# Optimization experiments

Measured on AMD Instinct MI355X. Metric: run time of the kernel, lower is better.

## Reference

```python
"""Two-layer interleaved hybrid decoder trunk (causal).

Layer 0 uses token mixer A (causal multi-scale pooling, PoolFormer style),
layer 1 uses token mixer B (MoBA block-sparse attention with learned block
choice, QK-norm and rotary). Every layer is a single pre-RMSNorm sub-layer whose
input projection also yields a SiLU gate path (Mamba-block style widening) that
multiplies the mixer output before the output projection.

Inputs:  x (BATCH, SEQ, D_MODEL) float32 plus per-layer weights.
Output:  (BATCH, SEQ, D_MODEL) float32 residual stream after DEPTH layers.
"""
import jax, jax.numpy as jnp
from jax import lax

D_MODEL = 1024
BATCH = 2
SEQ = 8192
DEPTH = 2

EXPAND = 2
D_INNER = EXPAND * D_MODEL
POOL_WINDOWS = (2, 4, 8, 16)
N_POOL_GROUPS = len(POOL_WINDOWS)
POOL_GROUP_DIM = D_INNER // N_POOL_GROUPS
HEAD_DIM = 128
N_HEADS = D_INNER // HEAD_DIM
MOBA_BLOCK = 256
MOBA_TOPK = 3
Q_CHUNK = 16
ROPE_THETA = 10000.0
EPS = 1e-6


def rms_norm(x, g):
    xf = x.astype(jnp.float32)
    y = xf * lax.rsqrt(jnp.mean(xf * xf, axis=-1, keepdims=True) + EPS)
    return (y * g.astype(jnp.float32)).astype(x.dtype)


def rope(x):
    S = x.shape[2]
    inv = ROPE_THETA ** (-jnp.arange(0, HEAD_DIM, 2, dtype=jnp.float32) / HEAD_DIM)
    ang = jnp.arange(S, dtype=jnp.float32)[:, None] * inv[None, :]
    cos, sin = jnp.cos(ang), jnp.sin(ang)
    xf = x.astype(jnp.float32)
    x1, x2 = xf[..., : HEAD_DIM // 2], xf[..., HEAD_DIM // 2:]
    out = jnp.concatenate([x1 * cos - x2 * sin, x2 * cos + x1 * sin], axis=-1)
    return out.astype(x.dtype)


def pool_mixer(u, w_pool, pool_scale):
    B, S, _ = u.shape
    uf = u.astype(jnp.float32).reshape(B, S, N_POOL_GROUPS, POOL_GROUP_DIM)
    cs = jnp.cumsum(uf, axis=1)
    pos = jnp.arange(1, S + 1, dtype=jnp.float32)
    outs = []
    for g, w in enumerate(POOL_WINDOWS):
        cg = cs[:, :, g]
        lag = jnp.pad(cg, ((0, 0), (w, 0), (0, 0)))[:, :S]
        cnt = jnp.minimum(pos, float(w))[None, :, None]
        outs.append((cg - lag) / cnt - uf[:, :, g])
    pooled = jnp.stack(outs, axis=2).astype(u.dtype)
    mixed = jnp.einsum('bsgc,gcd->bsgd', pooled, w_pool).reshape(B, S, D_INNER)
    return mixed * pool_scale


def pool_layer(x, norm_g, w_in, w_pool, pool_scale, w_out):
    h = rms_norm(x, norm_g)
    u, z = jnp.split(h @ w_in, 2, axis=-1)
    y = pool_mixer(u, w_pool, pool_scale) * jax.nn.silu(z)
    return x + y @ w_out


def moba_attention(q, k, v):
    B, H, S, dh = q.shape
    nb = -(-S // MOBA_BLOCK)
    pad = nb * MOBA_BLOCK - S
    kp = jnp.pad(k, ((0, 0), (0, 0), (0, pad), (0, 0)))
    vp = jnp.pad(v, ((0, 0), (0, 0), (0, pad), (0, 0)))
    kb = kp.reshape(B, H, nb, MOBA_BLOCK, dh)
    vb = vp.reshape(B, H, nb, MOBA_BLOCK, dh)
    k_mean = jnp.mean(kb.astype(jnp.float32), axis=3)

    q_blk = jnp.arange(S) // MOBA_BLOCK
    gate = jnp.einsum('bhsd,bhnd->bhsn', q.astype(jnp.float32), k_mean)
    past = jnp.arange(nb)[None, :] < q_blk[:, None]
    gate = jnp.where(past, gate, -jnp.inf)
    n_sel = min(MOBA_TOPK, nb)
    _, sel = lax.top_k(gate, n_sel)
    sel_valid = sel < q_blk[:, None]

    nc = S // Q_CHUNK

    def to_chunks(t):
        return jnp.moveaxis(t.reshape(B, H, nc, Q_CHUNK, *t.shape[3:]), 2, 0)

    scale = HEAD_DIM ** -0.5
    gather = jax.vmap(jax.vmap(lambda blocks, idx: blocks[idx]))

    def chunk_fn(args):
        c, qc, selc, validc = args
        start = c * Q_CHUNK
        own = start // MOBA_BLOCK
        k_own = lax.dynamic_slice_in_dim(kp, own * MOBA_BLOCK, MOBA_BLOCK, axis=2)
        v_own = lax.dynamic_slice_in_dim(vp, own * MOBA_BLOCK, MOBA_BLOCK, axis=2)
        q_pos = start + jnp.arange(Q_CHUNK)
        k_pos = own * MOBA_BLOCK + jnp.arange(MOBA_BLOCK)
        s_own = jnp.einsum('bhqd,bhkd->bhqk', qc, k_own).astype(jnp.float32) * scale
        s_own = jnp.where(k_pos[None, :] <= q_pos[:, None], s_own, -jnp.inf)
        k_sel = gather(kb, selc)
        v_sel = gather(vb, selc)
        s_sel = jnp.einsum('bhqd,bhqnkd->bhqnk', qc, k_sel).astype(jnp.float32) * scale
        s_sel = jnp.where(validc[..., None], s_sel, -jnp.inf)
        s = jnp.concatenate([s_own, s_sel.reshape(B, H, Q_CHUNK, n_sel * MOBA_BLOCK)], axis=-1)
        p = jax.nn.softmax(s, axis=-1).astype(v.dtype)
        p_own = p[..., :MOBA_BLOCK]
        p_sel = p[..., MOBA_BLOCK:].reshape(B, H, Q_CHUNK, n_sel, MOBA_BLOCK)
        return (jnp.einsum('bhqk,bhkd->bhqd', p_own, v_own)
                + jnp.einsum('bhqnk,bhqnkd->bhqd', p_sel, v_sel))

    out = lax.map(chunk_fn, (jnp.arange(nc), to_chunks(q), to_chunks(sel), to_chunks(sel_valid)))
    return jnp.moveaxis(out, 0, 2).reshape(B, H, S, dh)


def moba_layer(x, norm_g, w_in, q_norm, k_norm, w_out):
    B, S, _ = x.shape
    h = rms_norm(x, norm_g)
    q, k, v, z = jnp.split(h @ w_in, 4, axis=-1)

    def heads(t):
        return t.reshape(B, S, N_HEADS, HEAD_DIM).transpose(0, 2, 1, 3)

    q = rope(rms_norm(heads(q), q_norm))
    k = rope(rms_norm(heads(k), k_norm))
    v = heads(v)
    o = moba_attention(q, k, v).transpose(0, 2, 1, 3).reshape(B, S, D_INNER)
    return x + (o * jax.nn.silu(z)) @ w_out


def setup_inputs(seed: int = 0) -> dict:
    key = jax.random.key(seed)
    ks = jax.random.split(key, 12)
    f32 = jnp.float32
    nrm = jax.random.normal
    x = nrm(ks[0], (BATCH, SEQ, D_MODEL), f32)
    norm0 = 1.0 + 0.02 * nrm(ks[1], (D_MODEL,), f32)
    w_in0 = nrm(ks[2], (D_MODEL, 2 * D_INNER), f32) * D_MODEL ** -0.5
    w_pool0 = nrm(ks[3], (N_POOL_GROUPS, POOL_GROUP_DIM, POOL_GROUP_DIM), f32) * POOL_GROUP_DIM ** -0.5
    pool_scale0 = 1.0 + 0.02 * nrm(ks[4], (D_INNER,), f32)
    w_out0 = nrm(ks[5], (D_INNER, D_MODEL), f32) * D_INNER ** -0.5
    norm1 = 1.0 + 0.02 * nrm(ks[6], (D_MODEL,), f32)
    w_in1 = nrm(ks[7], (D_MODEL, 4 * D_INNER), f32) * D_MODEL ** -0.5
    q_norm1 = 1.0 + 0.02 * nrm(ks[8], (HEAD_DIM,), f32)
    k_norm1 = 1.0 + 0.02 * nrm(ks[9], (HEAD_DIM,), f32)
    w_out1 = nrm(ks[10], (D_INNER, D_MODEL), f32) * D_INNER ** -0.5
    return {"x": x,
            "norm0": norm0, "w_in0": w_in0, "w_pool0": w_pool0,
            "pool_scale0": pool_scale0, "w_out0": w_out0,
            "norm1": norm1, "w_in1": w_in1, "q_norm1": q_norm1,
            "k_norm1": k_norm1, "w_out1": w_out1}


def reference(x, norm0, w_in0, w_pool0, pool_scale0, w_out0,
              norm1, w_in1, q_norm1, k_norm1, w_out1):
    layers = (
        (pool_layer, (norm0, w_in0, w_pool0, pool_scale0, w_out0)),
        (moba_layer, (norm1, w_in1, q_norm1, k_norm1, w_out1)),
    )
    for i in range(DEPTH):
        layer_fn, params = layers[i]
        x = layer_fn(x, *params)
    return x
```

## Files before the change

### kernel.hip

```cpp
#include <hip/hip_runtime.h>
#include <hip/hip_cooperative_groups.h>
#include <cstdio>
#include <cstdint>
namespace cg = cooperative_groups;

#define LAS __attribute__((address_space(3)))
typedef unsigned short bf16_t;
typedef short bf16x8 __attribute__((ext_vector_type(8)));
typedef float f32x4 __attribute__((ext_vector_type(4)));
typedef float f32x2 __attribute__((ext_vector_type(2)));
typedef unsigned u32x4 __attribute__((ext_vector_type(4)));
typedef unsigned u32x2 __attribute__((ext_vector_type(2)));

constexpr int SEQ = 8192, NBATCH = 2, M = NBATCH * SEQ, D = 1024, DI = 2048, NH = 16, HD = 128, BLK = 256, NB = SEQ / BLK;
constexpr int NG = 4, HG = NH / NG, GW = HG * HD;
constexpr float EPS = 1e-6f;
constexpr float QSCALE = 0.08838834764831845f * 1.4426950408889634f;

constexpr size_t MiB = 1u << 20;
constexpr size_t WS_CTL = 0, CTL_BYTES = 65536;
constexpr size_t WS_BAR = 8192;
constexpr size_t WS_KMEAN = 1 * MiB;
constexpr size_t WS_SEL = 2 * MiB;
constexpr size_t WS_LPART = 3 * MiB;
// ... 10 lines not shown
#ifndef PH_MASK
#define PH_MASK 0xfff
#endif

__device__ __forceinline__ unsigned cvt_pk_bf16(float lo, float hi) { unsigned r; asm volatile("v_cvt_pk_bf16_f32 %0, %1, %2" : "=v"(r) : "v"(lo), "v"(hi)); return r; }
__device__ __forceinline__ float bf_lo(unsigned u) { return __uint_as_float(u << 16); }
__device__ __forceinline__ float bf_hi(unsigned u) { return __uint_as_float(u & 0xffff0000u); }
__device__ __forceinline__ float silu_f(float z) { return z * __builtin_amdgcn_rcpf(1.0f + __builtin_amdgcn_exp2f(-1.4426950408889634f * z)); }
__device__ __forceinline__ float wave_sum(float v) {
#pragma unroll
    for (int o = 1; o < 64; o <<= 1) v += __shfl_xor(v, o);
    return v;
}

namespace pg8 {
constexpr int BM = 256, BK = 64, HALF = 128, HTB = HALF * BK * 2, STAGE_BYTES = 8 * HTB, NXCD = 8, WGM = 8;
__host__ __device__ __forceinline__ int lds_byte(int r, int c) { const int st = (r >> 4) * 2 + (c >> 5), rr = r & 15, cc = c & 31, ob = rr * 64 + cc * 2; return st * 1024 + (ob ^ (((ob >> 9) & 1) << 5)); }
__host__ __device__ __forceinline__ void stage_rc(int b, int& R, int& C) { const int st = b / 1024, sb = b % 1024, swz = sb ^ (((sb >> 9) & 1) << 5); R = (st >> 1) * 16 + swz / 64; C = (st & 1) * 32 + (swz % 64) / 2; }
__host__ __device__ __forceinline__ int perm32(int rho) { const int n = rho >> 4, i = rho & 15; return 8 * (i >> 2) + 4 * n + (i & 3); }

struct Unit { int pm, pn; };
template <int LDA_, int LDB_, int K_> struct Gemm { const bf16_t* A; const bf16_t* Bt; static constexpr int lda = LDA_, ldb = LDB_, K = K_; };
struct StaticOrder {
    int nM, nN, nwg, G, c;
    __device__ void init(int M_, int N_, int G_, int c_) { nM = M_ / BM; nN = N_ / BM; nwg = nM * nN; G = G_; c = c_; }
    __device__ bool next(int i, Unit& u) const {
        const long L = (long)i * G + c; if (L >= nwg) return false;
        int wgid = (int)L; { const int q = nwg / NXCD, r = nwg % NXCD, xcd = wgid % NXCD, off = wgid / NXCD; wgid = (xcd < r ? xcd * (q + 1) : r * (q + 1) + (xcd - r) * q) + off; }
        const int nig = WGM * nN, gid = wgid / nig, fm = gid * WGM, gsz = (nM - fm) < WGM ? (nM - fm) : WGM;
        u.pm = fm + ((wgid % nig) % gsz); u.pn = (wgid % nig) / gsz; return true;
    }
};
template <class Epi, class Map, class GemmT>
__device__ __forceinline__ void gemm_phase(LAS unsigned char* lds, const GemmT g, const StaticOrder& S, const Map& MP, const Epi& E) {
    int tid_ = threadIdx.x; asm volatile("" : "+v"(tid_));
    const int tid = tid_, wid = __builtin_amdgcn_readfirstlane(tid >> 6), lane = tid & 63, wr = wid >> 2, wc = wid & 3, fr = lane & 15, fq = lane >> 4;
    constexpr int K = GemmT::K, nt = K / BK;
    unsigned voffA[2], voffB[2];
#pragma unroll
    for (int i = 0; i < 2; ++i) { int R, C; stage_rc(tid * 16 + i * 8192, R, C); const int Rb = Epi::PERM ? ((R & ~31) + perm32(R & 31)) : R;
        voffA[i] = (unsigned)(R * GemmT::lda + C) * 2u; voffB[i] = (unsigned)(Rb * GemmT::ldb + C) * 2u; }
    constexpr size_t kstep = (size_t)(BK * 2);
    constexpr size_t hstepA = (size_t)HALF * GemmT::lda * 2, hstepB = (size_t)HALF * GemmT::ldb * 2;
    const unsigned ldsw = (unsigned)wid * 1024u;
    const int aoff = lds_byte(wr * 64 + fr, fq * 8), boff = lds_byte(wc * 32 + fr, fq * 8);
#define PG8_SA(b, h) (((b) * 2 + (h)) * HTB)
#define PG8_SB(b, h) ((4 + (b) * 2 + (h)) * HTB)
#define PG8_STAGE(bufoff, gbase, voff) do { _Pragma("unroll") for (int _i = 0; _i < 2; ++_i) \
        __builtin_amdgcn_global_load_lds((const unsigned*)((const char*)(gbase) + (voff)[_i]), (LAS unsigned*)(lds + (bufoff) + ldsw + _i * 8192), 16, 0, 0); } while (0)
#define PG8_LDA(dst, b, h) do { _Pragma("unroll") for (int m = 0; m < 4; ++m) _Pragma("unroll") for (int k = 0; k < 2; ++k) dst[m][k] = *(const LAS bf16x8*)(lds + PG8_SA(b, h) + aoff + m * 2048 + k * 1024); } while (0)
#define PG8_LDB(dst, b, h) do { _Pragma("unroll") for (int n = 0; n < 2; ++n) _Pragma("unroll") for (int k = 0; k < 2; ++k) dst[n][k] = *(const LAS bf16x8*)(lds + PG8_SB(b, h) + boff + n * 2048 + k * 1024); } while (0)
#define PG8_MMA(ai, bj, At, Bt) do { __builtin_amdgcn_s_setprio(1); _Pragma("unroll") for (int m = 0; m < 4; ++m) _Pragma("unroll") for (int n = 0; n < 2; ++n) _Pragma("unroll") for (int k = 0; k < 2; ++k) \
        acc[ai][bj][m][n] = __builtin_amdgcn_mfma_f32_16x16x32_bf16(Bt[n][k], At[m][k], acc[ai][bj][m][n], 0, 0, 0); __builtin_amdgcn_s_setprio(0); } while (0)
#define PG8_WAIT_V(n) asm volatile("s_waitcnt vmcnt(" #n ")" ::: "memory")
#define PG8_WAIT_L(n) asm volatile("s_waitcnt lgkmcnt(" #n ")" ::: "memory")
#define PG8_BAR __builtin_amdgcn_s_barrier()
#define PG8_SCHED __builtin_amdgcn_sched_barrier(0)
    Unit cur, nxt; int ui = 0;
    if (!S.next(0, cur)) return;
    f32x4 acc[2][2][4][2];
#pragma unroll
    for (int a = 0; a < 2; ++a)
#pragma unroll
// ... 7 lines not shown
    PG8_STAGE(PG8_SB(0, 0), cB, voffB); PG8_STAGE(PG8_SB(0, 1), cB + hstepB, voffB); PG8_STAGE(PG8_SA(0, 0), cA, voffA); PG8_STAGE(PG8_SA(0, 1), cA + hstepA, voffA);
    if (wr == 1) PG8_BAR;
    PG8_WAIT_V(2); PG8_BAR;
    PG8_STAGE(PG8_SB(1, 0), cB + kstep, voffB); PG8_STAGE(PG8_SA(1, 0), cA + kstep, voffA); PG8_STAGE(PG8_SB(1, 1), cB + hstepB + kstep, voffB);
    PG8_WAIT_V(6); PG8_BAR;
    for (;;) {
        const bool has_next = S.next(ui + 1, nxt);
        const char* nA = has_next ? (const char*)(g.A + MP.a_off(nxt)) : cA; const char* nB = has_next ? (const char*)(g.Bt + MP.b_off(nxt)) : cB;
        for (int t = 0; t < nt; t += 2) {
            const bool last = (t == nt - 2);
            const char* a1 = cA + (size_t)(t + 1) * kstep;
            const char* a2 = last ? nA : cA + (size_t)(t + 2) * kstep; const char* b2 = last ? nB : cB + (size_t)(t + 2) * kstep;
            const char* a3 = a2 + kstep; const char* b3 = b2 + kstep;
            PG8_LDB(B0, 0, 0); PG8_LDB(B1, 0, 1); PG8_SCHED; PG8_LDA(At, 0, 0); PG8_STAGE(PG8_SA(1, 1), a1 + hstepA, voffA);
            PG8_WAIT_V(8); PG8_WAIT_L(0); PG8_BAR; PG8_MMA(0, 0, At, B0); PG8_MMA(0, 1, At, B1); PG8_BAR; PG8_SCHED;
            PG8_LDA(At, 0, 1); PG8_STAGE(PG8_SB(0, 0), b2, voffB); PG8_STAGE(PG8_SB(0, 1), b2 + hstepB, voffB); PG8_STAGE(PG8_SA(0, 0), a2, voffA);
            PG8_WAIT_V(8); PG8_WAIT_L(0); PG8_BAR; PG8_MMA(1, 0, At, B0); PG8_MMA(1, 1, At, B1); PG8_BAR; PG8_SCHED;
            PG8_LDB(B0, 1, 0); PG8_LDB(B1, 1, 1); PG8_SCHED; PG8_LDA(At, 1, 0); PG8_STAGE(PG8_SA(0, 1), a2 + hstepA, voffA);
            PG8_WAIT_V(8); PG8_WAIT_L(0); PG8_BAR; PG8_MMA(0, 0, At, B0); PG8_MMA(0, 1, At, B1); PG8_BAR; PG8_SCHED;
            PG8_LDA(At, 1, 1); PG8_STAGE(PG8_SB(1, 0), b3, voffB); PG8_STAGE(PG8_SB(1, 1), b3 + hstepB, voffB); PG8_STAGE(PG8_SA(1, 0), a3, voffA);
            PG8_WAIT_V(8); PG8_WAIT_L(0); PG8_BAR; PG8_MMA(1, 0, At, B0); PG8_MMA(1, 1, At, B1); PG8_BAR; PG8_SCHED;
        }
        if (wr == 0) PG8_BAR;
        E(acc, cur, wr, wc, fr, fq);
        if (!has_next) break;
#pragma unroll
        for (int a = 0; a < 2; ++a)
#pragma unroll
            for (int b = 0; b < 2; ++b)
#pragma unroll
                for (int m = 0; m < 4; ++m)
#pragma unroll
                    for (int n = 0; n < 2; ++n) acc[a][b][m][n] = (f32x4){0.f, 0.f, 0.f, 0.f};
        cur = nxt; cA = nA; cB = nB; ++ui;
        if (wr == 1) PG8_BAR;
    }
    PG8_WAIT_V(0);
    PG8_BAR;
#undef PG8_SA
#undef PG8_SB
#undef PG8_STAGE
#undef PG8_LDA
#undef PG8_LDB
#undef PG8_MMA
#undef PG8_WAIT_V
#undef PG8_WAIT_L
#undef PG8_BAR
#undef PG8_SCHED
}

template <int ldc, int tiles_per_dst, int silu_dst> struct EpiSplit {
    static constexpr bool PERM = true;
    bf16_t *d0, *d1, *d2, *d3;
    __device__ __forceinline__ void operator()(const f32x4 (&acc)[2][2][4][2], const Unit& u, int wr, int wc, int fr, int fq) const {
        const int di = u.pn / tiles_per_dst, ct = u.pn - di * tiles_per_dst;
        bf16_t* base = di == 0 ? d0 : di == 1 ? d1 : di == 2 ? d2 : d3; const bool act = (di == silu_dst);
        const int row0 = u.pm * BM + wr * 64 + fr, col0 = ct * BM + wc * 32 + 8 * fq;
#pragma unroll
        for (int ai = 0; ai < 2; ++ai)
#pragma unroll
            for (int m = 0; m < 4; ++m) { bf16_t* rowp = base + (size_t)(row0 + ai * HALF + m * 16) * ldc + col0;
#pragma unroll
                for (int bj = 0; bj < 2; ++bj) { f32x4 v0 = acc[ai][bj][m][0], v1 = acc[ai][bj][m][1];
                    if (act) { v0 = (f32x4){silu_f(v0[0]), silu_f(v0[1]), silu_f(v0[2]), silu_f(v0[3])}; v1 = (f32x4){silu_f(v1[0]), silu_f(v1[1]), silu_f(v1[2]), silu_f(v1[3])}; }
                    u32x4 w; w.x = cvt_pk_bf16(v0[0], v0[1]); w.y = cvt_pk_bf16(v0[2], v0[3]); w.z = cvt_pk_bf16(v1[0], v1[1]); w.w = cvt_pk_bf16(v1[2], v1[3]);
                    *(u32x4*)(rowp + bj * HALF) = w; } }
    }
};
struct EpiGate {
    static constexpr bool PERM = true; static constexpr int ldc = DI;
    bf16_t* Y; const bf16_t* SZ; const float* scale;
    __device__ __forceinline__ void operator()(const f32x4 (&acc)[2][2][4][2], const Unit& u, int wr, int wc, int fr, int fq) const {
        const int row0 = u.pm * BM + wr * 64 + fr, col0 = u.pn * BM + wc * 32 + 8 * fq;
        f32x4 sc[2][2];
#pragma unroll
        for (int bj = 0; bj < 2; ++bj) { sc[bj][0] = *(const f32x4*)(scale + col0 + bj * HALF); sc[bj][1] = *(const f32x4*)(scale + col0 + bj * HALF + 4); }
#pragma unroll
        for (int ai = 0; ai < 2; ++ai)
#pragma unroll
            for (int m = 0; m < 4; ++m) { const size_t off = (size_t)(row0 + ai * HALF + m * 16) * ldc + col0;
#pragma unroll
                for (int bj = 0; bj < 2; ++bj) { const u32x4 z = *(const u32x4*)(SZ + off + bj * HALF);
                    const f32x4 v0 = acc[ai][bj][m][0] * sc[bj][0], v1 = acc[ai][bj][m][1] * sc[bj][1];
                    u32x4 w; w.x = cvt_pk_bf16(v0[0] * bf_lo(z.x), v0[1] * bf_hi(z.x)); w.y = cvt_pk_bf16(v0[2] * bf_lo(z.y), v0[3] * bf_hi(z.y));
                    w.z = cvt_pk_bf16(v1[0] * bf_lo(z.z), v1[1] * bf_hi(z.z)); w.w = cvt_pk_bf16(v1[2] * bf_lo(z.w), v1[3] * bf_hi(z.w));
                    *(u32x4*)(Y + off + bj * HALF) = w; } }
    }
};
struct EpiRes {
    static constexpr bool PERM = false; static constexpr int ldc = D;
    const float* base; float* out;
    __device__ __forceinline__ void operator()(const f32x4 (&acc)[2][2][4][2], const Unit& u, int wr, int wc, int fr, int fq) const {
        const int row0 = u.pm * BM + wr * 64 + fr, col0 = u.pn * BM + wc * 32 + 4 * fq;
#pragma unroll
        for (int ai = 0; ai < 2; ++ai)
#pragma unroll
            for (int m = 0; m < 4; ++m) { const size_t off = (size_t)(row0 + ai * HALF + m * 16) * ldc + col0;
#pragma unroll
                for (int bj = 0; bj < 2; ++bj)
#pragma unroll
                    for (int n = 0; n < 2; ++n) { const f32x4 b = *(const f32x4*)(base + off + bj * HALF + n * 16); *(f32x4*)(out + off + bj * HALF + n * 16) = b + acc[ai][bj][m][n]; } }
    }
};
template <int lda, int ldb> struct MapPlain { __device__ __forceinline__ size_t a_off(const Unit& u) const { return (size_t)u.pm * BM * lda; } __device__ __forceinline__ size_t b_off(const Unit& u) const { return (size_t)u.pn * BM * ldb; } };
struct MapPool { __device__ __forceinline__ size_t a_off(const Unit& u) const { return (size_t)u.pm * BM * DI + (size_t)(u.pn >> 1) * 512; } __device__ __forceinline__ size_t b_off(const Unit& u) const { return (size_t)u.pn * BM * 512; } };
struct MapQkvz { int g; __device__ __forceinline__ size_t a_off(const Unit& u) const { return (size_t)u.pm * BM * D; } __device__ __forceinline__ size_t b_off(const Unit& u) const { return (size_t)((u.pn >> 1) * DI + g * GW + (u.pn & 1) * BM) * D; } };
}

#define XB_TMO      128
#define XB_XCNT(j)  (256  + 64 * (j))
#define XB_XSUB(j)  (1280 + 64 * (j))
#define XB_XGEN(j)  (2304 + 64 * (j))
#define XB_TOP      3328
#define XB_TOPGEN   3392
#define XCD_BAR_WORDS 3456
#define XB_SPIN_CAP (1u << 18)
__device__ __forceinline__ unsigned xb_ld(unsigned* p)              { return __hip_atomic_load(p, __ATOMIC_RELAXED, __HIP_MEMORY_SCOPE_AGENT); }
__device__ __forceinline__ unsigned xb_add(unsigned* p, unsigned v) { return __hip_atomic_fetch_add(p, v, __ATOMIC_RELAXED, __HIP_MEMORY_SCOPE_AGENT); }
__device__ __forceinline__ unsigned xb_xcc_id() { return (unsigned)__builtin_amdgcn_s_getreg((3 << 11) | 20) & 0xFu; }
#define XB_SPIN(cond, bar) do { unsigned _sp = 0; while (cond) { __builtin_amdgcn_s_sleep(1); \
    if ((++_sp & 255u) == 0u) { if (xb_ld(&(bar)[XB_TMO])) break; if (_sp > XB_SPIN_CAP) { atomicAdd(&(bar)[XB_TMO], 1u); break; } } } } while (0)
struct XcdBarrier { unsigned* bar; unsigned x; volatile LAS unsigned* st; };
__device__ __forceinline__ XcdBarrier xcd_barrier_post(unsigned* bar, volatile LAS unsigned* st) {
    XcdBarrier b; b.bar = bar; b.x = xb_xcc_id(); b.st = st;
    if (threadIdx.x == 0) (void)xb_add(&bar[XB_XCNT(b.x)], 1u);
    return b;
// ... 179 lines not shown
        SYNC(2);
        if (IN(3) && (PH_MASK & 8)) {
            int tid = threadIdx.x; asm volatile("" : "+v"(tid)); const int lane = tid & 63, wave = __builtin_amdgcn_readfirstlane(tid >> 6); (void)lane; (void)wave;
            pg8::Gemm<DI, 512, 512> g{POOLED, WP}; pg8::StaticOrder S; S.init(M, DI, G, bx);
            pg8::EpiGate E{U, SZ0, pool_scale0}; pg8::MapPool MP;
            pg8::gemm_phase(lds, g, S, MP, E);
        }
        SYNC(3);
        if (IN(4) && (PH_MASK & 16)) {
            int tid = threadIdx.x; asm volatile("" : "+v"(tid)); const int lane = tid & 63, wave = __builtin_amdgcn_readfirstlane(tid >> 6); (void)lane; (void)wave;
            pg8::Gemm<DI, DI, DI> g{U, WOUT0}; pg8::StaticOrder S; S.init(M, D, G, bx);
            pg8::EpiRes E{XIN, out}; pg8::MapPlain<DI, DI> MP;
            pg8::gemm_phase(lds, g, S, MP, E);
        }
        SYNC(4);
        if (IN(5) && (PH_MASK & 32)) {
            int tid = threadIdx.x; asm volatile("" : "+v"(tid)); const int lane = tid & 63, wave = __builtin_amdgcn_readfirstlane(tid >> 6); (void)lane; (void)wave;
            const int gw = bx * 8 + wave, NGW = G * 8;
            for (int m = gw; m < M; m += NGW) rms_row(out + (size_t)m * D, norm1, H1 + (size_t)m * D, lane);
        }
        SYNC(5);
#pragma unroll
        for (int g = 0; g < NG; ++g) {
            const int pb = 6 + 4 * g;
            if (IN(pb) && (PH_MASK & 64)) {
            int tid = threadIdx.x; asm volatile("" : "+v"(tid)); const int lane = tid & 63, wave = __builtin_amdgcn_readfirstlane(tid >> 6); (void)lane; (void)wave;
                if (g > 0) { const int gc = g - 1;
                for (int idx = bx * NTHREADS + tid; idx < M * HG * 16; idx += G * NTHREADS) {
                    const int pair = idx >> 4, ch = idx & 15, m = pair >> 2, hl = pair & 3;
                    const unsigned sel = SEL[(size_t)m * NH + gc * HG + hl];
                    float o[8]; float l = LPART[(size_t)pair * 4 + 3];
                    { const u32x4 v = *(const u32x4*)(OPART + ((size_t)pair * 4 + 3) * HD + ch * 8);
                      o[0] = bf_lo(v.x); o[1] = bf_hi(v.x); o[2] = bf_lo(v.y); o[3] = bf_hi(v.y); o[4] = bf_lo(v.z); o[5] = bf_hi(v.z); o[6] = bf_lo(v.w); o[7] = bf_hi(v.w); }
#pragma unroll
                    for (int e = 0; e < 3; ++e) if (((sel >> (8 * e)) & 0xffu) != 0xffu) {
                        const u32x4 v = *(const u32x4*)(OPART + ((size_t)pair * 4 + e) * HD + ch * 8); l += LPART[(size_t)pair * 4 + e];
                        o[0] += bf_lo(v.x); o[1] += bf_hi(v.x); o[2] += bf_lo(v.y); o[3] += bf_hi(v.y); o[4] += bf_lo(v.z); o[5] += bf_hi(v.z); o[6] += bf_lo(v.w); o[7] += bf_hi(v.w); }
                    const float rl = 1.0f / l;
                                        u32x4 w; w.x = cvt_pk_bf16(o[0] * rl, o[1] * rl); w.y = cvt_pk_bf16(o[2] * rl, o[3] * rl);
                    w.z = cvt_pk_bf16(o[4] * rl, o[5] * rl); w.w = cvt_pk_bf16(o[6] * rl, o[7] * rl);
                    *(u32x4*)(AT + (size_t)m * DI + gc * GW + hl * HD + ch * 8) = w;
                }
                }
                pg8::Gemm<D, D, D> gm{H1, WIN1}; pg8::StaticOrder S; S.init(M, 4 * GW, G, bx);
                pg8::EpiSplit<GW, 2, 3> E{QG, KG, VG, SZG}; pg8::MapQkvz MP{g};
                pg8::gemm_phase(lds, gm, S, MP, E);
            }
            SYNC(pb);
            if (IN(pb + 1) && (PH_MASK & 128)) {
            int tid = threadIdx.x; asm volatile("" : "+v"(tid)); const int lane = tid & 63, wave = __builtin_amdgcn_readfirstlane(tid >> 6); (void)lane; (void)wave;
                LAS float* wsum = (LAS float*)lds;
                const int j8 = (lane & 7) * 8, rsub = lane >> 3;
                f32x4 gq[4], gk[4];
                gq[0] = *(const f32x4*)(q_norm1 + j8); gq[1] = *(const f32x4*)(q_norm1 + j8 + 4); gq[2] = *(const f32x4*)(q_norm1 + 64 + j8); gq[3] = *(const f32x4*)(q_norm1 + 68 + j8);
                gk[0] = *(const f32x4*)(k_norm1 + j8); gk[1] = *(const f32x4*)(k_norm1 + j8 + 4); gk[2] = *(const f32x4*)(k_norm1 + 64 + j8); gk[3] = *(const f32x4*)(k_norm1 + 68 + j8);
#pragma unroll 1
                for (int unit = bx; unit < 8 * NB; unit += G) {
                    const int bh = unit >> 5, n = unit & 31, b = bh >> 2, hl = bh & 3;
                    float ks[16];
#pragma unroll
                    for (int e = 0; e < 16; ++e) ks[e] = 0.f;
#pragma unroll 1
                    for (int hb = 0; hb < 2; ++hb) {
                    u32x4 ka[2], kc[2], qa[2], qc[2]; f32x4 tb[2][4];
#pragma unroll
                    for (int it = 0; it < 2; ++it) {
                        const int pos = n * BLK + wave * 32 + (hb * 2 + it) * 8 + rsub;
                        const size_t off = (size_t)(b * SEQ + pos) * GW + hl * HD + j8;
                        ka[it] = *(const u32x4*)(KG + off); kc[it] = *(const u32x4*)(KG + off + 64);
                        qa[it] = *(const u32x4*)(QG + off); qc[it] = *(const u32x4*)(QG + off + 64);
                        const f32x4* tp = (const f32x4*)(TAB + pos * 64 + j8);
                        tb[it][0] = tp[0]; tb[it][1] = tp[1]; tb[it][2] = tp[2]; tb[it][3] = tp[3];
                    }
#pragma unroll
                    for (int it = 0; it < 2; ++it) {
                        const int pos = n * BLK + wave * 32 + (hb * 2 + it) * 8 + rsub;
                        const size_t off = (size_t)(b * SEQ + pos) * GW + hl * HD + j8;
                        float cs[8], sn[8];
#pragma unroll
                        for (int e = 0; e < 4; ++e) { cs[2 * e] = tb[it][e].x; sn[2 * e] = tb[it][e].y; cs[2 * e + 1] = tb[it][e].z; sn[2 * e + 1] = tb[it][e].w; }
#pragma unroll
                        for (int which = 0; which < 2; ++which) {
                            const u32x4 va = which == 0 ? ka[it] : qa[it], vc = which == 0 ? kc[it] : qc[it];
                            float x1[8] = {bf_lo(va.x), bf_hi(va.x), bf_lo(va.y), bf_hi(va.y), bf_lo(va.z), bf_hi(va.z), bf_lo(va.w), bf_hi(va.w)};
                            float x2[8] = {bf_lo(vc.x), bf_hi(vc.x), bf_lo(vc.y), bf_hi(vc.y), bf_lo(vc.z), bf_hi(vc.z), bf_lo(vc.w), bf_hi(vc.w)};
                            float ss = 0.f;
#pragma unroll
                            for (int e = 0; e < 8; ++e) ss += x1[e] * x1[e] + x2[e] * x2[e];
                            ss += __shfl_xor(ss, 1); ss += __shfl_xor(ss, 2); ss += __shfl_xor(ss, 4);
                            const float rstd = (which == 0 ? 1.0f : QSCALE) / sqrtf(ss * (1.f / HD) + EPS);
                            float o1[8], o2[8];
#pragma unroll
                            for (int e = 0; e < 8; ++e) {
                                const float g1 = which == 0 ? gk[e >> 2][e & 3] : gq[e >> 2][e & 3], g2 = which == 0 ? gk[2 + (e >> 2)][e & 3] : gq[2 + (e >> 2)][e & 3];
                                const float y1 = x1[e] * rstd * g1, y2 = x2[e] * rstd * g2;
                                o1[e] = y1 * cs[e] - y2 * sn[e]; o2[e] = y2 * cs[e] + y1 * sn[e];
                                if (which == 0) { ks[e] += o1[e]; ks[8 + e] += o2[e]; }
                            }
                            u32x4 w1, w2;
                            w1.x = cvt_pk_bf16(o1[0], o1[1]); w1.y = cvt_pk_bf16(o1[2], o1[3]); w1.z = cvt_pk_bf16(o1[4], o1[5]); w1.w = cvt_pk_bf16(o1[6], o1[7]);
                            w2.x = cvt_pk_bf16(o2[0], o2[1]); w2.y = cvt_pk_bf16(o2[2], o2[3]); w2.z = cvt_pk_bf16(o2[4], o2[5]); w2.w = cvt_pk_bf16(o2[6], o2[7]);
                            bf16_t* dstp = which == 0 ? KG : QG;
                            *(u32x4*)(dstp + off) = w1; *(u32x4*)(dstp + off + 64) = w2;
                        }
                    }
                    }
#pragma unroll
                    for (int e = 0; e < 16; ++e) { float v = ks[e]; v += __shfl_xor(v, 8); v += __shfl_xor(v, 16); v += __shfl_xor(v, 32); ks[e] = v; }
                    if (lane < 8) {
#pragma unroll
                        for (int e = 0; e < 8; ++e) { wsum[wave * 128 + j8 + e] = ks[e]; wsum[wave * 128 + 64 + j8 + e] = ks[8 + e]; }
                    }
                    __syncthreads();
                    if (tid < 128) { float sv = 0.f;
#pragma unroll
                        for (int w8 = 0; w8 < 8; ++w8) sv += wsum[w8 * 128 + tid];
                        KMEAN[((size_t)(g * 8 + bh) * NB + n) * HD + tid] = sv * (1.f / BLK); }
                    __syncthreads();
                }
            }
            SYNC(pb + 1);
            if (IN(pb + 2) && (PH_MASK & 256)) {
            int tid = threadIdx.x; asm volatile("" : "+v"(tid)); const int lane = tid & 63, wave = __builtin_amdgcn_readfirstlane(tid >> 6); (void)lane; (void)wave;
                LAS float* km = (LAS float*)lds;
                LAS float* mv = (LAS float*)(lds + 16384);
                LAS int* mi = (LAS int*)(lds + 16384 + 3072);
                LAS unsigned* lcnt = (LAS unsigned*)(lds + 16384 + 6144);
                LAS unsigned* lbase = lcnt + 32;
                if (tid < 32) lcnt[tid] = 0u;
                __syncthreads();
#pragma unroll 1
                for (int unit = bx; unit < 8 * NB; unit += G) {
                    const int bh = unit >> 5, qb = unit & 31, b = bh >> 2, hl = bh & 3;
                    const int qi = tid & 255, hf = tid >> 8;
                    const int s = qb * BLK + qi; const size_t mrow = (size_t)b * SEQ + s;
                    if (qb > 0) {
                        u32x4 qv[16];
#pragma unroll
                        for (int c = 0; c < 16; ++c) qv[c] = *(const u32x4*)(QG + mrow * GW + hl * HD + c * 8);
                        for (int c = tid; c < qb * 32; c += NTHREADS) *(LAS f32x4*)(km + c * 4) = *(const f32x4*)(KMEAN + (size_t)(g * 8 + bh) * NB * HD + c * 4);
                        __syncthreads();
                        float v0 = -INFINITY, v1 = -INFINITY, v2 = -INFINITY; int i0 = 255, i1 = 255, i2 = 255;
#pragma unroll 1
                        for (int n = hf; n < qb; n += 2) {
                            float acc = 0.f;
// ... 15 lines not shown
                                    if (g0) { v2 = v1; i2 = i1; v1 = v0; i1 = i0; v0 = acc; i0 = n; }
                                    else if (g1) { v2 = v1; i2 = i1; v1 = acc; i1 = n; }
                                    else if (g2) { v2 = acc; i2 = n; }
                                } }
                            SEL[mrow * NH + g * HG + hl] = (unsigned)i0 | ((unsigned)i1 << 8) | ((unsigned)i2 << 16);
                            if (i0 < 255) rk0 = atomicAdd((unsigned*)&lcnt[i0], 1u);
                            if (i1 < 255) rk1 = atomicAdd((unsigned*)&lcnt[i1], 1u);
                            if (i2 < 255) rk2 = atomicAdd((unsigned*)&lcnt[i2], 1u);
                        }
                        __syncthreads();
                        if (tid < 32) { const unsigned c = lcnt[tid]; lbase[tid] = c ? atomicAdd(&CNT[g * 256 + bh * NB + tid], c) : 0u; lcnt[tid] = 0u; }
                        __syncthreads();
                        if (hf == 0) {
                            if (i0 < 255) LIST[(size_t)(bh * NB + i0) * SEQ + lbase[i0] + rk0] = (unsigned short)(s | (0 << 13));
                            if (i1 < 255) LIST[(size_t)(bh * NB + i1) * SEQ + lbase[i1] + rk1] = (unsigned short)(s | (1 << 13));
                            if (i2 < 255) LIST[(size_t)(bh * NB + i2) * SEQ + lbase[i2] + rk2] = (unsigned short)(s | (2 << 13));
                        }
                        __syncthreads();
                    } else if (hf == 0) {
                        SEL[mrow * NH + g * HG + hl] = 0x00ffffffu;
                    }
                }
            }
            SYNC(pb + 2);
            if (IN(pb + 3) && (PH_MASK & 512)) {
            int tid = threadIdx.x; asm volatile("" : "+v"(tid)); const int lane = tid & 63, wave = __builtin_amdgcn_readfirstlane(tid >> 6); (void)lane; (void)wave;
                LAS unsigned char* Ks = lds;
                LAS unsigned char* Vt = lds + 256 * 272;
                LAS int* pre = (LAS int*)(lds + 256 * 272 + 128 * 528);
                LAS float* red = (LAS float*)(lds + 256 * 272 + 128 * 528 + 2048);
                {
                    float mq = 0.f, mk = 0.f;
                    if (tid < 128) { mq = fabsf(q_norm1[tid]); mk = fabsf(k_norm1[tid]); }
#pragma unroll
                    for (int o = 1; o < 64; o <<= 1) { mq = fmaxf(mq, __shfl_xor(mq, o)); mk = fmaxf(mk, __shfl_xor(mk, o)); }
                    if (lane == 0) { red[wave * 2] = mq; red[wave * 2 + 1] = mk; }
                    if (tid < 256) pre[tid + 1] = 1 + (int)((CNT[g * 256 + tid] + 255u) >> 8);
                    if (tid == 0) pre[0] = 0;
                    __syncthreads();
                    if (tid == 0) { int a = 0; for (int i = 1; i <= 256; ++i) { a += pre[i]; pre[i] = a; } }
                    __syncthreads();
                }
                const float MSH = 128.0f * QSCALE * fmaxf(red[0], red[2]) * fmaxf(red[1], red[3]) * 1.02f;
                const int total = pre[256];
                const int fr = lane & 15, fq = lane >> 4;
                const int istart = (int)(((long)total * bx) / G), iend = (int)(((long)total * (bx + 1)) / G);
                int cur_li = -1;
#pragma unroll 1
// ... 102 lines not shown
                        for (int dt = 0; dt < 8; ++dt) {
                            u32x4 vv; vv.x = va[dt].x; vv.y = va[dt].y; vv.z = vb[dt].x; vv.w = vb[dt].y; const bf16x8 vf = __builtin_bit_cast(bf16x8, vv);
                            oacc[0][dt] = __builtin_amdgcn_mfma_f32_16x16x32_bf16(vf, pb[0], oacc[0][dt], 0, 0, 0);
                            oacc[1][dt] = __builtin_amdgcn_mfma_f32_16x16x32_bf16(vf, pb[1], oacc[1][dt], 0, 0, 0);
                        }
                    }
#pragma unroll
                    for (int t = 0; t < 2; ++t) {
                        const float l = lacc[t][0];
                        if (qok[t]) {
                            const size_t pair = (rowbase + qpos[t]) * HG + hl;
                            bf16_t* op = OPART + (pair * 4 + qslot[t]) * HD + fq * 4;
                            const bf16_t* zp = SZG + (rowbase + qpos[t]) * GW + hl * HD + fq * 4;
                            u32x2 zz[8];
#pragma unroll
                            for (int dt = 0; dt < 8; ++dt) zz[dt] = *(const u32x2*)(zp + dt * 16);
#pragma unroll
                            for (int dt = 0; dt < 8; ++dt) { u32x2 w; w.x = cvt_pk_bf16(oacc[t][dt][0] * bf_lo(zz[dt].x), oacc[t][dt][1] * bf_hi(zz[dt].x)); w.y = cvt_pk_bf16(oacc[t][dt][2] * bf_lo(zz[dt].y), oacc[t][dt][3] * bf_hi(zz[dt].y)); *(u32x2*)(op + dt * 16) = w; }
                            if (fq == 0) LPART[pair * 4 + qslot[t]] = l;
                        }
                    }
                }
            }
            SYNC(pb + 3);
        }
        if (IN(6 + 4 * NG) && (PH_MASK & 1024)) {
            int tid = threadIdx.x; asm volatile("" : "+v"(tid)); const int lane = tid & 63, wave = __builtin_amdgcn_readfirstlane(tid >> 6); (void)lane; (void)wave;
            { const int gc = NG - 1;
                for (int idx = bx * NTHREADS + tid; idx < M * HG * 16; idx += G * NTHREADS) {
                    const int pair = idx >> 4, ch = idx & 15, m = pair >> 2, hl = pair & 3;
                    const unsigned sel = SEL[(size_t)m * NH + gc * HG + hl];
                    float o[8]; float l = LPART[(size_t)pair * 4 + 3];
                    { const u32x4 v = *(const u32x4*)(OPART + ((size_t)pair * 4 + 3) * HD + ch * 8);
                      o[0] = bf_lo(v.x); o[1] = bf_hi(v.x); o[2] = bf_lo(v.y); o[3] = bf_hi(v.y); o[4] = bf_lo(v.z); o[5] = bf_hi(v.z); o[6] = bf_lo(v.w); o[7] = bf_hi(v.w); }
#pragma unroll
                    for (int e = 0; e < 3; ++e) if (((sel >> (8 * e)) & 0xffu) != 0xffu) {
                        const u32x4 v = *(const u32x4*)(OPART + ((size_t)pair * 4 + e) * HD + ch * 8); l += LPART[(size_t)pair * 4 + e];
                        o[0] += bf_lo(v.x); o[1] += bf_hi(v.x); o[2] += bf_lo(v.y); o[3] += bf_hi(v.y); o[4] += bf_lo(v.z); o[5] += bf_hi(v.z); o[6] += bf_lo(v.w); o[7] += bf_hi(v.w); }
                    const float rl = 1.0f / l;
                                        u32x4 w; w.x = cvt_pk_bf16(o[0] * rl, o[1] * rl); w.y = cvt_pk_bf16(o[2] * rl, o[3] * rl);
                    w.z = cvt_pk_bf16(o[4] * rl, o[5] * rl); w.w = cvt_pk_bf16(o[6] * rl, o[7] * rl);
                    *(u32x4*)(AT + (size_t)m * DI + gc * GW + hl * HD + ch * 8) = w;
                }
            }
        }
        SYNC(6 + 4 * NG);
        if (IN(7 + 4 * NG) && (PH_MASK & 2048)) {
            int tid = threadIdx.x; asm volatile("" : "+v"(tid)); const int lane = tid & 63, wave = __builtin_amdgcn_readfirstlane(tid >> 6); (void)lane; (void)wave;
            pg8::Gemm<DI, DI, DI> gm{AT, WOUT1}; pg8::StaticOrder S; S.init(M, D, G, bx);
            pg8::EpiRes E{out, out}; pg8::MapPlain<DI, DI> MP;
            pg8::gemm_phase(lds, gm, S, MP, E);
        }
    }
}

constexpr int NPHASES = 6 + 4 * NG + 2;

extern "C" void kernel_launch(void* const* d_in, const int* in_sizes, int n_in, void* d_out, int out_size, void* d_ws, size_t ws_size, hipStream_t stream) {
    static int grid = 0;
    if (grid == 0) {
        int dev = 0, cus = 0, per_cu = 0;
        hipGetDevice(&dev);
        hipDeviceGetAttribute(&cus, hipDeviceAttributeMultiprocessorCount, dev);
        hipFuncSetAttribute((const void*)mega_fwd, hipFuncAttributeMaxDynamicSharedMemorySize, LDS_BYTES);
        hipOccupancyMaxActiveBlocksPerMultiprocessor(&per_cu, (const void*)mega_fwd, NTHREADS, LDS_BYTES);
        if (per_cu < 1) { fprintf(stderr, "kernel_launch: occupancy query says %d blocks per CU\n", per_cu); per_cu = 1; }
        grid = cus;
        if (ws_size < WS_END) fprintf(stderr, "kernel_launch: workspace too small: %zu < %zu\n", ws_size, (size_t)WS_END);
    }
    hipMemsetAsync((char*)d_ws + WS_CTL, 0, CTL_BYTES, stream);
    Args a{};
    for (int i = 0; i < 11; ++i) a.in[i] = (const float*)d_in[i];
    a.out = (float*)d_out; a.ws = (unsigned char*)d_ws; a.pad = 0;
#if defined(MK_PER_PHASE)
    for (int ph = 0; ph < NPHASES; ++ph) { a.ph_lo = ph; a.ph_hi = ph + 1; a.coop = 0; hipLaunchKernelGGL(mega_fwd, dim3(grid), dim3(NTHREADS), LDS_BYTES, stream, a); }
#else
    a.ph_lo = 0; a.ph_hi = NPHASES; a.coop = 1;
    void* kargs[] = {&a};
    hipError_t e = hipLaunchCooperativeKernel((const void*)mega_fwd, dim3(grid), dim3(NTHREADS), kargs, LDS_BYTES, stream);
// ... 4 lines not shown
```

Before: 1.273 ms.

## Fuse QK-norm, rotary and key-block means into the QKVZ projection epilogue

The separate per-group phase that reread Q and K from global memory to apply RMS-norm, rotary embedding and compute per-block key means is removed. That work now runs in the QKVZ GEMM epilogue on accumulators. A new B-row permutation gives each wave whole head-dim halves, and LDS is used to reduce row sums of squares and key sums across waves. This eliminates one grid-wide sync per group and a global read-modify-write of Q/K, at the cost of a heavier epilogue with extra barriers and LDS traffic inside the GEMM.

```diff
diff --git a/kernel.hip b/kernel.hip
--- a/kernel.hip
+++ b/kernel.hip
@@ -56,10 +56,11 @@
 struct Unit { int pm, pn; };
 template <int LDA_, int LDB_, int K_> struct Gemm { const bf16_t* A; const bf16_t* Bt; static constexpr int lda = LDA_, ldb = LDB_, K = K_; };
 struct StaticOrder {
-    int nM, nN, nwg, G, c;
+    int nM, nN, nwg, G, c, base = 0, nr = 1 << 30;
     __device__ void init(int M_, int N_, int G_, int c_) { nM = M_ / BM; nN = N_ / BM; nwg = nM * nN; G = G_; c = c_; }
     __device__ bool next(int i, Unit& u) const {
-        const long L = (long)i * G + c; if (L >= nwg) return false;
+        if (i >= nr) return false;
+        const long L = (long)(base + i) * G + c; if (L >= nwg) return false;
         int wgid = (int)L; { const int q = nwg / NXCD, r = nwg % NXCD, xcd = wgid % NXCD, off = wgid / NXCD; wgid = (xcd < r ? xcd * (q + 1) : r * (q + 1) + (xcd - r) * q) + off; }
         const int nig = WGM * nN, gid = wgid / nig, fm = gid * WGM, gsz = (nM - fm) < WGM ? (nM - fm) : WGM;
         u.pm = fm + ((wgid % nig) % gsz); u.pn = (wgid % nig) / gsz; return true;
@@ -72,7 +73,7 @@
     constexpr int K = GemmT::K, nt = K / BK;
     unsigned voffA[2], voffB[2];
 #pragma unroll
-    for (int i = 0; i < 2; ++i) { int R, C; stage_rc(tid * 16 + i * 8192, R, C); const int Rb = Epi::PERM ? ((R & ~31) + perm32(R & 31)) : R;
+    for (int i = 0; i < 2; ++i) { int R, C; stage_rc(tid * 16 + i * 8192, R, C); const int Rb = Epi::PERM == 1 ? ((R & ~31) + perm32(R & 31)) : Epi::PERM == 2 ? (64 * ((R >> 4) & 1) + 16 * (R >> 5) + (R & 15)) : R;
         voffA[i] = (unsigned)(R * GemmT::lda + C) * 2u; voffB[i] = (unsigned)(Rb * GemmT::ldb + C) * 2u; }
     constexpr size_t kstep = (size_t)(BK * 2);
     constexpr size_t hstepA = (size_t)HALF * GemmT::lda * 2, hstepB = (size_t)HALF * GemmT::ldb * 2;
@@ -126,7 +127,7 @@
             PG8_WAIT_V(8); PG8_WAIT_L(0); PG8_BAR; PG8_MMA(1, 0, At, B0); PG8_MMA(1, 1, At, B1); PG8_BAR; PG8_SCHED;
         }
         if (wr == 0) PG8_BAR;
-        E(acc, cur, wr, wc, fr, fq);
+        if constexpr (!Epi::AFTER_DRAIN) E(acc, cur, wr, wc, fr, fq);
         if (!has_next) break;
 #pragma unroll
         for (int a = 0; a < 2; ++a)
@@ -141,6 +142,7 @@
     }
     PG8_WAIT_V(0);
     PG8_BAR;
+    if constexpr (Epi::AFTER_DRAIN) E(acc, cur, wr, wc, fr, fq);
 #undef PG8_SA
 #undef PG8_SB
 #undef PG8_STAGE
@@ -154,7 +156,7 @@
 }
 
 template <int ldc, int tiles_per_dst, int silu_dst> struct EpiSplit {
-    static constexpr bool PERM = true;
+    static constexpr int PERM = 1; static constexpr bool AFTER_DRAIN = false;
     bf16_t *d0, *d1, *d2, *d3;
     __device__ __forceinline__ void operator()(const f32x4 (&acc)[2][2][4][2], const Unit& u, int wr, int wc, int fr, int fq) const {
         const int di = u.pn / tiles_per_dst, ct = u.pn - di * tiles_per_dst;
@@ -172,7 +174,7 @@
     }
 };
 struct EpiGate {
-    static constexpr bool PERM = true; static constexpr int ldc = DI;
+    static constexpr int PERM = 1; static constexpr bool AFTER_DRAIN = false; static constexpr int ldc = DI;
     bf16_t* Y; const bf16_t* SZ; const float* scale;
     __device__ __forceinline__ void operator()(const f32x4 (&acc)[2][2][4][2], const Unit& u, int wr, int wc, int fr, int fq) const {
         const int row0 = u.pm * BM + wr * 64 + fr, col0 = u.pn * BM + wc * 32 + 8 * fq;
@@ -192,7 +194,7 @@
     }
 };
 struct EpiRes {
-    static constexpr bool PERM = false; static constexpr int ldc = D;
+    static constexpr int PERM = 0; static constexpr bool AFTER_DRAIN = false; static constexpr int ldc = D;
     const float* base; float* out;
     __device__ __forceinline__ void operator()(const f32x4 (&acc)[2][2][4][2], const Unit& u, int wr, int wc, int fr, int fq) const {
         const int row0 = u.pm * BM + wr * 64 + fr, col0 = u.pn * BM + wc * 32 + 4 * fq;
@@ -206,6 +208,79 @@
                     for (int n = 0; n < 2; ++n) { const f32x4 b = *(const f32x4*)(base + off + bj * HALF + n * 16); *(f32x4*)(out + off + bj * HALF + n * 16) = b + acc[ai][bj][m][n]; } }
     }
 };
+struct EpiQkvz {
+    static constexpr int PERM = 2; static constexpr bool AFTER_DRAIN = false;
+    bf16_t *q, *k, *v, *sz; const float *gq, *gk; const f32x2* tab; float* kmean; LAS unsigned char* xl;
+    __device__ __forceinline__ void operator()(const f32x4 (&acc)[2][2][4][2], const Unit& u, int wr_, int wc_, int fr_, int fq_) const {
+        int wr = wr_, wc = wc_, fr = fr_, fq = fq_;
+        asm volatile("" : "+s"(wr), "+s"(wc), "+v"(fr), "+v"(fq));
+        const int part = u.pn >> 1, ct = u.pn & 1;
+        const int row0 = u.pm * BM + wr * 64 + fr, colb = ct * BM + wc * 16 + fq * 4;
+        if (part >= 2) {
+            bf16_t* base = part == 2 ? v : sz;
+#pragma unroll
+            for (int ai = 0; ai < 2; ++ai)
+#pragma unroll
+                for (int m = 0; m < 4; ++m) { bf16_t* rowp = base + (size_t)(row0 + ai * HALF + m * 16) * GW + colb;
+#pragma unroll
+                    for (int bj = 0; bj < 2; ++bj)
+#pragma unroll
+                        for (int n = 0; n < 2; ++n) { f32x4 t = acc[ai][bj][m][n];
+                            if (part == 3) t = (f32x4){silu_f(t[0]), silu_f(t[1]), silu_f(t[2]), silu_f(t[3])};
+                            u32x2 w; w.x = cvt_pk_bf16(t[0], t[1]); w.y = cvt_pk_bf16(t[2], t[3]); *(u32x2*)(rowp + bj * HALF + n * 64) = w; } }
+        } else {
+            LAS float* P = (LAS float*)xl;
+#pragma unroll
+            for (int ai = 0; ai < 2; ++ai)
+#pragma unroll
+                for (int m = 0; m < 4; ++m)
+#pragma unroll
+                    for (int bj = 0; bj < 2; ++bj) { const f32x4 a = acc[ai][bj][m][0], b = acc[ai][bj][m][1];
+                        float sq = (a[0] * a[0] + a[1] * a[1]) + (a[2] * a[2] + a[3] * a[3]) + (b[0] * b[0] + b[1] * b[1]) + (b[2] * b[2] + b[3] * b[3]);
+                        sq += __shfl_xor(sq, 16); sq += __shfl_xor(sq, 32);
+                        if (fq == 0) P[(ai * HALF + wr * 64 + m * 16 + fr) * 8 + bj * 4 + wc] = sq; }
+            asm volatile("s_waitcnt lgkmcnt(0)" ::: "memory"); __builtin_amdgcn_s_barrier(); asm volatile("" ::: "memory");
+            const float* gain = part == 0 ? gq : gk; const float sc = part == 0 ? QSCALE : 1.0f;
+            const f32x4 g1 = *(const f32x4*)(gain + wc * 16 + fq * 4), g2 = *(const f32x4*)(gain + 64 + wc * 16 + fq * 4);
+            bf16_t* base = part == 0 ? q : k;
+            f32x4 ks[2][2];
+#pragma unroll
+            for (int bj = 0; bj < 2; ++bj) { ks[bj][0] = (f32x4){0.f, 0.f, 0.f, 0.f}; ks[bj][1] = (f32x4){0.f, 0.f, 0.f, 0.f}; }
+#pragma unroll
+            for (int ai = 0; ai < 2; ++ai)
+#pragma unroll
+                for (int m = 0; m < 4; ++m) { const int r = ai * HALF + wr * 64 + m * 16 + fr, R = u.pm * BM + r, pos = R & (SEQ - 1);
+                    const f32x4* tp = (const f32x4*)(tab + pos * 64 + wc * 16 + fq * 4);
+                    const f32x4 t0 = tp[0], t1 = tp[1];
+                    const f32x4 cs = {t0.x, t0.z, t1.x, t1.z}, sn = {t0.y, t0.w, t1.y, t1.w};
+                    bf16_t* rowp = base + (size_t)R * GW + colb;
+#pragma unroll
+                    for (int bj = 0; bj < 2; ++bj) { const f32x4 pp = *(const LAS f32x4*)(P + r * 8 + bj * 4);
+                        const float rstd = sc / sqrtf(((pp.x + pp.y) + (pp.z + pp.w)) * (1.f / HD) + EPS);
+                        const f32x4 x1 = acc[ai][bj][m][0] * rstd * g1, x2 = acc[ai][bj][m][1] * rstd * g2;
+                        const f32x4 o1 = x1 * cs - x2 * sn, o2 = x2 * cs + x1 * sn;
+                        ks[bj][0] += o1; ks[bj][1] += o2; asm volatile("" : "+v"(ks[bj][0]), "+v"(ks[bj][1]));
+                        u32x2 w1, w2; w1.x = cvt_pk_bf16(o1[0], o1[1]); w1.y = cvt_pk_bf16(o1[2], o1[3]); w2.x = cvt_pk_bf16(o2[0], o2[1]); w2.y = cvt_pk_bf16(o2[2], o2[3]);
+                        *(u32x2*)(rowp + bj * HALF) = w1; *(u32x2*)(rowp + bj * HALF + 64) = w2; }
+                    asm volatile("" ::: "memory"); }
+            if (part == 1) {
+                LAS float* KS = (LAS float*)(xl + 8192);
+#pragma unroll
+                for (int bj = 0; bj < 2; ++bj)
+#pragma unroll
+                    for (int n = 0; n < 2; ++n)
+#pragma unroll
+                        for (int e = 0; e < 4; ++e) { float vsum = ks[bj][n][e]; vsum += __shfl_xor(vsum, 1); vsum += __shfl_xor(vsum, 2); vsum += __shfl_xor(vsum, 4); vsum += __shfl_xor(vsum, 8);
+                            if (fr == 0) KS[wr * 256 + bj * HALF + n * 64 + wc * 16 + fq * 4 + e] = vsum; }
+                asm volatile("s_waitcnt lgkmcnt(0)" ::: "memory"); __builtin_amdgcn_s_barrier(); asm volatile("" ::: "memory");
+                const int t_ = threadIdx.x;
+                if (t_ < 256) { const float vv = KS[t_] + KS[256 + t_]; const int hl = ct * 2 + (t_ >> 7), d = t_ & 127, b = u.pm >> 5, nb = u.pm & 31;
+                    kmean[((size_t)(b * HG + hl) * NB + nb) * HD + d] = vv * (1.f / BLK); }
+            }
+        }
+    }
+};
+struct MapPlain_marker_unused {};
 template <int lda, int ldb> struct MapPlain { __device__ __forceinline__ size_t a_off(const Unit& u) const { return (size_t)u.pm * BM * lda; } __device__ __forceinline__ size_t b_off(const Unit& u) const { return (size_t)u.pn * BM * ldb; } };
 struct MapPool { __device__ __forceinline__ size_t a_off(const Unit& u) const { return (size_t)u.pm * BM * DI + (size_t)(u.pn >> 1) * 512; } __device__ __forceinline__ size_t b_off(const Unit& u) const { return (size_t)u.pn * BM * 512; } };
 struct MapQkvz { int g; __device__ __forceinline__ size_t a_off(const Unit& u) const { return (size_t)u.pm * BM * D; } __device__ __forceinline__ size_t b_off(const Unit& u) const { return (size_t)((u.pn >> 1) * DI + g * GW + (u.pn & 1) * BM) * D; } };
@@ -431,7 +506,7 @@
         SYNC(5);
 #pragma unroll
         for (int g = 0; g < NG; ++g) {
-            const int pb = 6 + 4 * g;
+            const int pb = 6 + 3 * g;
             if (IN(pb) && (PH_MASK & 64)) {
             int tid = threadIdx.x; asm volatile("" : "+v"(tid)); const int lane = tid & 63, wave = __builtin_amdgcn_readfirstlane(tid >> 6); (void)lane; (void)wave;
                 if (g > 0) { const int gc = g - 1;
@@ -452,84 +527,11 @@
                 }
                 }
                 pg8::Gemm<D, D, D> gm{H1, WIN1}; pg8::StaticOrder S; S.init(M, 4 * GW, G, bx);
-                pg8::EpiSplit<GW, 2, 3> E{QG, KG, VG, SZG}; pg8::MapQkvz MP{g};
+                pg8::EpiQkvz E{QG, KG, VG, SZG, q_norm1, k_norm1, TAB, KMEAN + (size_t)g * 8 * NB * HD, lds + 131072}; pg8::MapQkvz MP{g};
                 pg8::gemm_phase(lds, gm, S, MP, E);
             }
             SYNC(pb);
-            if (IN(pb + 1) && (PH_MASK & 128)) {
-            int tid = threadIdx.x; asm volatile("" : "+v"(tid)); const int lane = tid & 63, wave = __builtin_amdgcn_readfirstlane(tid >> 6); (void)lane; (void)wave;
-                LAS float* wsum = (LAS float*)lds;
-                const int j8 = (lane & 7) * 8, rsub = lane >> 3;
-                f32x4 gq[4], gk[4];
-                gq[0] = *(const f32x4*)(q_norm1 + j8); gq[1] = *(const f32x4*)(q_norm1 + j8 + 4); gq[2] = *(const f32x4*)(q_norm1 + 64 + j8); gq[3] = *(const f32x4*)(q_norm1 + 68 + j8);
-                gk[0] = *(const f32x4*)(k_norm1 + j8); gk[1] = *(const f32x4*)(k_norm1 + j8 + 4); gk[2] = *(const f32x4*)(k_norm1 + 64 + j8); gk[3] = *(const f32x4*)(k_norm1 + 68 + j8);
-#pragma unroll 1
-                for (int unit = bx; unit < 8 * NB; unit += G) {
-                    const int bh = unit >> 5, n = unit & 31, b = bh >> 2, hl = bh & 3;
-                    float ks[16];
-#pragma unroll
-                    for (int e = 0; e < 16; ++e) ks[e] = 0.f;
-#pragma unroll 1
-                    for (int hb = 0; hb < 2; ++hb) {
-                    u32x4 ka[2], kc[2], qa[2], qc[2]; f32x4 tb[2][4];
-#pragma unroll
-                    for (int it = 0; it < 2; ++it) {
-                        const int pos = n * BLK + wave * 32 + (hb * 2 + it) * 8 + rsub;
-                        const size_t off = (size_t)(b * SEQ + pos) * GW + hl * HD + j8;
-                        ka[it] = *(const u32x4*)(KG + off); kc[it] = *(const u32x4*)(KG + off + 64);
-                        qa[it] = *(const u32x4*)(QG + off); qc[it] = *(const u32x4*)(QG + off + 64);
-                        const f32x4* tp = (const f32x4*)(TAB + pos * 64 + j8);
-                        tb[it][0] = tp[0]; tb[it][1] = tp[1]; tb[it][2] = tp[2]; tb[it][3] = tp[3];
-                    }
-#pragma unroll
-                    for (int it = 0; it < 2; ++it) {
-                        const int pos = n * BLK + wave * 32 + (hb * 2 + it) * 8 + rsub;
-                        const size_t off = (size_t)(b * SEQ + pos) * GW + hl * HD + j8;
-                        float cs[8], sn[8];
-#pragma unroll
-                        for (int e = 0; e < 4; ++e) { cs[2 * e] = tb[it][e].x; sn[2 * e] = tb[it][e].y; cs[2 * e + 1] = tb[it][e].z; sn[2 * e + 1] = tb[it][e].w; }
-#pragma unroll
-                        for (int which = 0; which < 2; ++which) {
-                            const u32x4 va = which == 0 ? ka[it] : qa[it], vc = which == 0 ? kc[it] : qc[it];
-                            float x1[8] = {bf_lo(va.x), bf_hi(va.x), bf_lo(va.y), bf_hi(va.y), bf_lo(va.z), bf_hi(va.z), bf_lo(va.w), bf_hi(va.w)};
-                            float x2[8] = {bf_lo(vc.x), bf_hi(vc.x), bf_lo(vc.y), bf_hi(vc.y), bf_lo(vc.z), bf_hi(vc.z), bf_lo(vc.w), bf_hi(vc.w)};
-                            float ss = 0.f;
-#pragma unroll
-                            for (int e = 0; e < 8; ++e) ss += x1[e] * x1[e] + x2[e] * x2[e];
-                            ss += __shfl_xor(ss, 1); ss += __shfl_xor(ss, 2); ss += __shfl_xor(ss, 4);
-                            const float rstd = (which == 0 ? 1.0f : QSCALE) / sqrtf(ss * (1.f / HD) + EPS);
-                            float o1[8], o2[8];
-#pragma unroll
-                            for (int e = 0; e < 8; ++e) {
-                                const float g1 = which == 0 ? gk[e >> 2][e & 3] : gq[e >> 2][e & 3], g2 = which == 0 ? gk[2 + (e >> 2)][e & 3] : gq[2 + (e >> 2)][e & 3];
-                                const float y1 = x1[e] * rstd * g1, y2 = x2[e] * rstd * g2;
-                                o1[e] = y1 * cs[e] - y2 * sn[e]; o2[e] = y2 * cs[e] + y1 * sn[e];
-                                if (which == 0) { ks[e] += o1[e]; ks[8 + e] += o2[e]; }
-                            }
-                            u32x4 w1, w2;
-                            w1.x = cvt_pk_bf16(o1[0], o1[1]); w1.y = cvt_pk_bf16(o1[2], o1[3]); w1.z = cvt_pk_bf16(o1[4], o1[5]); w1.w = cvt_pk_bf16(o1[6], o1[7]);
-                            w2.x = cvt_pk_bf16(o2[0], o2[1]); w2.y = cvt_pk_bf16(o2[2], o2[3]); w2.z = cvt_pk_bf16(o2[4], o2[5]); w2.w = cvt_pk_bf16(o2[6], o2[7]);
-                            bf16_t* dstp = which == 0 ? KG : QG;
-                            *(u32x4*)(dstp + off) = w1; *(u32x4*)(dstp + off + 64) = w2;
-                        }
-                    }
-                    }
-#pragma unroll
-                    for (int e = 0; e < 16; ++e) { float v = ks[e]; v += __shfl_xor(v, 8); v += __shfl_xor(v, 16); v += __shfl_xor(v, 32); ks[e] = v; }
-                    if (lane < 8) {
-#pragma unroll
-                        for (int e = 0; e < 8; ++e) { wsum[wave * 128 + j8 + e] = ks[e]; wsum[wave * 128 + 64 + j8 + e] = ks[8 + e]; }
-                    }
-                    __syncthreads();
-                    if (tid < 128) { float sv = 0.f;
-#pragma unroll
-                        for (int w8 = 0; w8 < 8; ++w8) sv += wsum[w8 * 128 + tid];
-                        KMEAN[((size_t)(g * 8 + bh) * NB + n) * HD + tid] = sv * (1.f / BLK); }
-                    __syncthreads();
-                }
-            }
-            SYNC(pb + 1);
-            if (IN(pb + 2) && (PH_MASK & 256)) {
+            if (IN(pb + 1) && (PH_MASK & 256)) {
             int tid = threadIdx.x; asm volatile("" : "+v"(tid)); const int lane = tid & 63, wave = __builtin_amdgcn_readfirstlane(tid >> 6); (void)lane; (void)wave;
                 LAS float* km = (LAS float*)lds;
                 LAS float* mv = (LAS float*)(lds + 16384);
@@ -591,8 +593,8 @@
                     }
                 }
             }
-            SYNC(pb + 2);
-            if (IN(pb + 3) && (PH_MASK & 512)) {
+            SYNC(pb + 1);
+            if (IN(pb + 2) && (PH_MASK & 512)) {
             int tid = threadIdx.x; asm volatile("" : "+v"(tid)); const int lane = tid & 63, wave = __builtin_amdgcn_readfirstlane(tid >> 6); (void)lane; (void)wave;
                 LAS unsigned char* Ks = lds;
                 LAS unsigned char* Vt = lds + 256 * 272;
@@ -741,9 +743,9 @@
                     }
                 }
             }
-            SYNC(pb + 3);
-        }
-        if (IN(6 + 4 * NG) && (PH_MASK & 1024)) {
+            SYNC(pb + 2);
+        }
+        if (IN(6 + 3 * NG) && (PH_MASK & 1024)) {
             int tid = threadIdx.x; asm volatile("" : "+v"(tid)); const int lane = tid & 63, wave = __builtin_amdgcn_readfirstlane(tid >> 6); (void)lane; (void)wave;
             { const int gc = NG - 1;
                 for (int idx = bx * NTHREADS + tid; idx < M * HG * 16; idx += G * NTHREADS) {
@@ -763,8 +765,8 @@
                 }
             }
         }
-        SYNC(6 + 4 * NG);
-        if (IN(7 + 4 * NG) && (PH_MASK & 2048)) {
+        SYNC(6 + 3 * NG);
+        if (IN(7 + 3 * NG) && (PH_MASK & 2048)) {
             int tid = threadIdx.x; asm volatile("" : "+v"(tid)); const int lane = tid & 63, wave = __builtin_amdgcn_readfirstlane(tid >> 6); (void)lane; (void)wave;
             pg8::Gemm<DI, DI, DI> gm{AT, WOUT1}; pg8::StaticOrder S; S.init(M, D, G, bx);
             pg8::EpiRes E{out, out}; pg8::MapPlain<DI, DI> MP;
@@ -773,7 +775,7 @@
     }
 }
 
-constexpr int NPHASES = 6 + 4 * NG + 2;
+constexpr int NPHASES = 6 + 3 * NG + 2;
 
 extern "C" void kernel_launch(void* const* d_in, const int* in_sizes, int n_in, void* d_out, int out_size, void* d_ws, size_t ws_size, hipStream_t stream) {
     static int grid = 0;
```

Measured after the change: 1.263 ms. No clear change (-0.8%).
